# Optimization experiments

Measured on AMD Instinct MI355X. Metric: run time of the kernel, lower is better.

The kernel has to match this reference:

```python
"""Two-layer hybrid decoder trunk that interleaves gated-DeltaNet and MoBA layers.

Layer i uses token mixer (i mod 2). Layer 0 is gated DeltaNet linear attention: chunked delta rule, short causal conv on q/k/v, per-head decay. Layer 1 is MoBA block-sparse attention with rotary positions.
In every layer a single combined input projection produces the mixer's head-group inputs, a 4-head cross-attention query into 256 memory tokens, and a SiLU gate path. The gate has the width of the concatenated head outputs and multiplies them before one output projection.
Pre-RMSNorm, plain residual adds, final RMSNorm.

Inputs:  x (BATCH, SEQ, D_MODEL) f32, mem (BATCH, 256, D_MODEL) f32,
         positions (BATCH, SEQ) int32, per-layer weights.
Output:  (BATCH, SEQ, D_MODEL)
"""
import math
import jax
import jax.numpy as jnp
from jax import lax

D_MODEL = 1024
BATCH = 8
SEQ = 4096
DEPTH = 2

N_MIXERS = 2
N_MEM = 256
HEAD_DIM = 64
MIX_HEADS = 12
MEM_HEADS = 4
MIX_WIDTH = MIX_HEADS * HEAD_DIM
MEM_WIDTH = MEM_HEADS * HEAD_DIM
GATE_WIDTH = MIX_WIDTH + MEM_WIDTH
CONV_WIDTH = 4
DELTA_CHUNK = 64
MOBA_BLOCK = 256
MOBA_TOPK = 3
MOBA_QCHUNK = 32
ROPE_THETA = 10000.0
NORM_EPS = 1e-6
MASK_VALUE = -1e30
DELTA_IN = 3 * MIX_WIDTH + GATE_WIDTH + MEM_WIDTH + 2 * MIX_HEADS
MOBA_IN = 3 * MIX_WIDTH + GATE_WIDTH + MEM_WIDTH


def rmsnorm(x, g):
    xf = x.astype(jnp.float32)
    y = xf * lax.rsqrt(jnp.mean(xf * xf, axis=-1, keepdims=True) + NORM_EPS)
    return (y * g.astype(jnp.float32)).astype(x.dtype)


def l2norm(x):
    xf = x.astype(jnp.float32)
    return xf * lax.rsqrt(jnp.sum(xf * xf, axis=-1, keepdims=True) + NORM_EPS)


def apply_rope(x, positions):
    d = x.shape[-1]
    half = d // 2
    inv_freq = ROPE_THETA ** (-jnp.arange(half, dtype=jnp.float32) * (2.0 / d))
    ang = positions.astype(jnp.float32)[..., None] * inv_freq
    cos = jnp.cos(ang)[:, :, None, :]
    sin = jnp.sin(ang)[:, :, None, :]
    xf = x.astype(jnp.float32)
    x1, x2 = xf[..., :half], xf[..., half:]
    return jnp.concatenate([x1 * cos - x2 * sin, x2 * cos + x1 * sin], axis=-1).astype(x.dtype)


def causal_short_conv(x, w):
    c = x.shape[-1]
    return lax.conv_general_dilated(
        x, w.astype(x.dtype)[:, None, :], window_strides=(1,),
        padding=[(CONV_WIDTH - 1, 0)], dimension_numbers=('NWC', 'WIO', 'NWC'),
        feature_group_count=c)


def gated_delta_rule(q, k, v, log_decay, beta):
    B_, S_, H_, dk = q.shape
    dv = v.shape[-1]
    C = DELTA_CHUNK
    N = S_ // C

    def to_chunks(t):
        t = t.reshape((B_, N, C, H_) + t.shape[3:])
        return jnp.moveaxis(t, (1, 3), (0, 2))

    qc = to_chunks(q * (dk ** -0.5))
    kc = to_chunks(k)
    vc = to_chunks(v)
    gcum = jnp.cumsum(to_chunks(log_decay), axis=-1)
    bc = to_chunks(beta)
    tri_incl = jnp.tril(jnp.ones((C, C), dtype=bool))
    tri_strict = jnp.tril(jnp.ones((C, C), dtype=bool), -1)
    decay = jnp.exp(jnp.where(tri_incl, gcum[..., :, None] - gcum[..., None, :], -jnp.inf))
    kb = kc * bc[..., None]
    lower = jnp.where(tri_strict, jnp.einsum('nbhid,nbhjd->nbhij', kb, kc) * decay, 0.0)
    eye = jnp.eye(C, dtype=jnp.float32)
    rhs = jnp.concatenate([vc * bc[..., None], kb * jnp.exp(gcum)[..., None]], axis=-1)
    sol = lax.linalg.triangular_solve(eye + lower, rhs, left_side=True, lower=True,
                                      unit_diagonal=True)
    u, w = sol[..., :dv], sol[..., dv:]
    attn_intra = jnp.where(tri_incl, jnp.einsum('nbhid,nbhjd->nbhij', qc, kc) * decay, 0.0)

    def step(state, xs):
        q_i, k_i, u_i, w_i, g_i, a_i = xs
        v_new = u_i - jnp.einsum('bhcd,bhde->bhce', w_i, state)
        o = (jnp.einsum('bhcd,bhde->bhce', q_i * jnp.exp(g_i)[..., None], state)
             + jnp.einsum('bhij,bhje->bhie', a_i, v_new))
        g_last = g_i[..., -1:]
        state = (state * jnp.exp(g_last)[..., None]
                 + jnp.einsum('bhcd,bhce->bhde', k_i * jnp.exp(g_last - g_i)[..., None], v_new))
        return state, o

    s0 = jnp.zeros((B_, H_, dk, dv), jnp.float32)
    _, o = lax.scan(step, s0, (qc, kc, u, w, gcum, attn_intra))
    return jnp.moveaxis(o, (0, 2), (1, 3)).reshape(B_, S_, H_, dv)


def moba_attention(q, k, v):
    B_, S_, H_, d = q.shape
    nb = max(-(-S_ // MOBA_BLOCK), MOBA_TOPK)
    sp = nb * MOBA_BLOCK
    pad = ((0, 0), (0, sp - S_), (0, 0), (0, 0))
    kblk = jnp.moveaxis(jnp.pad(k, pad), 2, 1).reshape(B_, H_, nb, MOBA_BLOCK, d)
    vblk = jnp.moveaxis(jnp.pad(v, pad), 2, 1).reshape(B_, H_, nb, MOBA_BLOCK, d)
    kmean = jnp.mean(kblk.astype(jnp.float32), axis=3)
    nq = S_ // MOBA_QCHUNK
    qch = jnp.moveaxis(q, 2, 1).reshape(B_, H_, nq, MOBA_QCHUNK, d).transpose(2, 0, 1, 3, 4)
    scale = d ** -0.5
    bidx = jnp.arange(B_)[:, None, None]
    hidx = jnp.arange(H_)[None, :, None]
    blocks = jnp.arange(nb)

    def one_chunk(args):
        c, qc = args
        qpos = c * MOBA_QCHUNK + jnp.arange(MOBA_QCHUNK)
        own = (c * MOBA_QCHUNK) // MOBA_BLOCK
        gate = jnp.einsum('bhqd,bhnd->bhqn', qc.astype(jnp.float32), kmean)
        gate = jnp.where(blocks < own, gate, -jnp.inf)
        top_val, top_idx = lax.top_k(gate, MOBA_TOPK)
        sel_valid = jnp.isfinite(top_val)
        kown = lax.dynamic_index_in_dim(kblk, own, axis=2, keepdims=False)
        vown = lax.dynamic_index_in_dim(vblk, own, axis=2, keepdims=False)
        kpos = own * MOBA_BLOCK + jnp.arange(MOBA_BLOCK)
        causal = kpos[None, :] <= qpos[:, None]
        logit_own = jnp.einsum('bhqd,bhkd->bhqk', qc, kown).astype(jnp.float32) * scale
        logits = [jnp.where(causal, logit_own, MASK_VALUE)]
        for s in range(MOBA_TOPK):
            ks = kblk[bidx, hidx, top_idx[..., s]]
            ls = jnp.einsum('bhqd,bhqkd->bhqk', qc, ks).astype(jnp.float32) * scale
            logits.append(jnp.where(sel_valid[..., s, None], ls, MASK_VALUE))
        p = jax.nn.softmax(jnp.concatenate(logits, axis=-1), axis=-1).astype(v.dtype)
        out = jnp.einsum('bhqk,bhkd->bhqd', p[..., :MOBA_BLOCK], vown)
        for s in range(MOBA_TOPK):
            vs = vblk[bidx, hidx, top_idx[..., s]]
            ps = p[..., (s + 1) * MOBA_BLOCK:(s + 2) * MOBA_BLOCK]
            out = out + jnp.einsum('bhqk,bhqkd->bhqd', ps, vs)
        return out

    out = lax.map(one_chunk, (jnp.arange(nq), qch))
    return out.transpose(1, 0, 3, 2, 4).reshape(B_, S_, H_, d)


def memory_attention(mq, mem, mem_norm_g, w_mem_kv):
    B_, S_, _ = mq.shape
    kv = rmsnorm(mem, mem_norm_g) @ w_mem_kv
    mk, mv = jnp.split(kv, 2, axis=-1)
    mk = mk.reshape(B_, -1, MEM_HEADS, HEAD_DIM)
    mv = mv.reshape(B_, -1, MEM_HEADS, HEAD_DIM)
    q = mq.reshape(B_, S_, MEM_HEADS, HEAD_DIM)
    logits = jnp.einsum('bshd,bmhd->bhsm', q, mk).astype(jnp.float32) * (HEAD_DIM ** -0.5)
    p = jax.nn.softmax(logits, axis=-1).astype(mv.dtype)
    return jnp.einsum('bhsm,bmhd->bshd', p, mv).reshape(B_, S_, MEM_WIDTH)


def gated_output(mix, memo, z, w_out):
    y = jnp.concatenate([mix, memo.astype(mix.dtype)], axis=-1) * jax.nn.silu(z)
    return y @ w_out


def delta_layer(h, mem, norm_g, w_in, conv_w, a_log, dt_bias, o_norm, mem_norm_g, w_mem_kv, w_out):
    B_, S_, _ = h.shape
    proj = rmsnorm(h, norm_g) @ w_in
    i1 = 3 * MIX_WIDTH
    i2 = i1 + GATE_WIDTH
    i3 = i2 + MEM_WIDTH
    qkv, z, mq, ba = jnp.split(proj, [i1, i2, i3], axis=-1)
    qkv = jax.nn.silu(causal_short_conv(qkv, conv_w))
    q, k, v = [t.reshape(B_, S_, MIX_HEADS, HEAD_DIM) for t in jnp.split(qkv, 3, axis=-1)]
    b_raw, a_raw = jnp.split(ba.astype(jnp.float32), 2, axis=-1)
    beta = jax.nn.sigmoid(b_raw)
    log_decay = -jnp.exp(a_log.astype(jnp.float32)) * jax.nn.softplus(a_raw + dt_bias.astype(jnp.float32))
    o = gated_delta_rule(l2norm(q), l2norm(k), v.astype(jnp.float32), log_decay, beta)
    o = rmsnorm(o, o_norm).reshape(B_, S_, MIX_WIDTH).astype(h.dtype)
    m = memory_attention(mq, mem, mem_norm_g, w_mem_kv)
    return gated_output(o, m, z, w_out)


def moba_layer(h, mem, positions, norm_g, w_in, mem_norm_g, w_mem_kv, w_out):
    B_, S_, _ = h.shape
    proj = rmsnorm(h, norm_g) @ w_in
    q, k, v, z, mq = jnp.split(proj, [MIX_WIDTH, 2 * MIX_WIDTH, 3 * MIX_WIDTH,
                                      3 * MIX_WIDTH + GATE_WIDTH], axis=-1)
    q = apply_rope(q.reshape(B_, S_, MIX_HEADS, HEAD_DIM), positions)
    k = apply_rope(k.reshape(B_, S_, MIX_HEADS, HEAD_DIM), positions)
    v = v.reshape(B_, S_, MIX_HEADS, HEAD_DIM)
    o = moba_attention(q, k, v).reshape(B_, S_, MIX_WIDTH)
    m = memory_attention(mq, mem, mem_norm_g, w_mem_kv)
    return gated_output(o, m, z, w_out)


def setup_inputs(seed: int = 0) -> dict:
    key = jax.random.key(seed)
    ks = jax.random.split(key, 24)
    f32 = jnp.float32

    def dense(k, fan_in, fan_out):
        return jax.random.normal(k, (fan_in, fan_out), f32) * fan_in ** -0.5

    def gain(k, n):
        return 1.0 + 0.05 * jax.random.normal(k, (n,), f32)

    x = jax.random.normal(ks[0], (BATCH, SEQ, D_MODEL), f32)
    mem = jax.random.normal(ks[1], (BATCH, N_MEM, D_MODEL), f32)
    start = jax.random.randint(ks[2], (BATCH, 1), 0, 1024, dtype=jnp.int32)
    positions = start + jnp.arange(SEQ, dtype=jnp.int32)[None, :]
    dt = jnp.exp(jax.random.uniform(ks[7], (MIX_HEADS,), f32,
                                    minval=math.log(1e-3), maxval=math.log(1e-1)))
    return {
        'x': x,
        'mem': mem,
        'positions': positions,
        'norm_0': gain(ks[3], D_MODEL),
        'w_in_0': dense(ks[4], D_MODEL, DELTA_IN),
        'conv_w_0': jax.random.normal(ks[5], (CONV_WIDTH, 3 * MIX_WIDTH), f32) * CONV_WIDTH ** -0.5,
        'a_log_0': jnp.log(jax.random.uniform(ks[6], (MIX_HEADS,), f32, minval=1.0, maxval=16.0)),
        'dt_bias_0': dt + jnp.log(-jnp.expm1(-dt)),
        'o_norm_0': gain(ks[8], HEAD_DIM),
        'mem_norm_0': gain(ks[9], D_MODEL),
        'w_mem_kv_0': dense(ks[10], D_MODEL, 2 * MEM_WIDTH),
        'w_out_0': dense(ks[11], GATE_WIDTH, D_MODEL),
        'norm_1': gain(ks[12], D_MODEL),
        'w_in_1': dense(ks[13], D_MODEL, MOBA_IN),
        'mem_norm_1': gain(ks[14], D_MODEL),
        'w_mem_kv_1': dense(ks[15], D_MODEL, 2 * MEM_WIDTH),
        'w_out_1': dense(ks[16], GATE_WIDTH, D_MODEL),
        'final_norm': gain(ks[17], D_MODEL),
    }


def reference(x, mem, positions, norm_0, w_in_0, conv_w_0, a_log_0, dt_bias_0, o_norm_0,
              mem_norm_0, w_mem_kv_0, w_out_0, norm_1, w_in_1, mem_norm_1, w_mem_kv_1,
              w_out_1, final_norm):
    layers = [
        ('delta', (norm_0, w_in_0, conv_w_0, a_log_0, dt_bias_0, o_norm_0,
                   mem_norm_0, w_mem_kv_0, w_out_0)),
        ('moba', (norm_1, w_in_1, mem_norm_1, w_mem_kv_1, w_out_1)),
    ]
    h = x
    for i in range(DEPTH):
        kind, params = layers[i]
        if i % N_MIXERS == 0:
            h = h + delta_layer(h, mem, *params)
        else:
            h = h + moba_layer(h, mem, positions, *params)
    return rmsnorm(h, final_norm)
```

## Files before the change

### kernel.hip

```cpp
#include <hip/hip_runtime.h>
#include <hip/hip_cooperative_groups.h>
#include <hip/hip_bf16.h>
#include <cstdio>
#include <cstdint>
#include <cmath>
namespace pg8 {
#define PG8_LAS __attribute__((address_space(3)))
typedef unsigned short bf16_t;
typedef short bf16x8 __attribute__((ext_vector_type(8)));
typedef float f32x4 __attribute__((ext_vector_type(4)));
typedef unsigned u32x4 __attribute__((ext_vector_type(4)));
constexpr int BM = 256, BK = 64, HALF = 128, HTB = HALF * BK * 2  , STAGE_BYTES = 8 * HTB, NXCD = 8, WGM = 8;

__host__ __device__ __forceinline__ int lds_byte(int r, int c) { const int st = (r >> 4) * 2 + (c >> 5), rr = r & 15, cc = c & 31, ob = rr * 64 + cc * 2; return st * 1024 + (ob ^ (((ob >> 9) & 1) << 5)); }
__host__ __device__ __forceinline__ void stage_rc(int b, int& R, int& C) { const int st = b / 1024, sb = b % 1024, swz = sb ^ (((sb >> 9) & 1) << 5); R = (st >> 1) * 16 + swz / 64; C = (st & 1) * 32 + (swz % 64) / 2; }
__host__ __device__ __forceinline__ int perm32(int rho) { const int n = rho >> 4, i = rho & 15; return 8 * (i >> 2) + 4 * n + (i & 3); }

struct Unit { int pm, pn; };
struct Gemm { const bf16_t* A; const bf16_t* Bt; int M, N, K; };
__device__ __forceinline__ unsigned cvt_pk_bf16(float lo, float hi) { unsigned r; asm volatile("v_cvt_pk_bf16_f32 %0, %1, %2" : "=v"(r) : "v"(lo), "v"(hi)); return r; }
typedef float f32x2 __attribute__((ext_vector_type(2)));
template <class Epi, class Sched, bool ALIGN_EPI = false, bool SP2 = false>
__device__ __forceinline__ void gemm_phase(PG8_LAS unsigned char* lds, const Gemm g, const Sched& S, const Epi& E, const int wave_s) {
    int lane_ = __builtin_amdgcn_mbcnt_hi(~0u, __builtin_amdgcn_mbcnt_lo(~0u, 0u)); asm volatile("" : "+v"(lane_)); const int tid = wave_s * 64 + lane_; const int wid = wave_s, lane = tid & 63, wr = wid >> 2, wc = wid & 3, fr = lane & 15, fq = lane >> 4;
// ... 399 lines not shown
__device__ __forceinline__ float dppf(float v, const int ctrl_dummy);
#define DPP_ADD(v, ctrl) ((v) + __builtin_bit_cast(float, __builtin_amdgcn_update_dpp(0, __builtin_bit_cast(int, (v)), (ctrl), 0xf, 0xf, true)))
__device__ __forceinline__ float row8_sum(float v) { v = DPP_ADD(v, 0xB1); v = DPP_ADD(v, 0x4E); v = DPP_ADD(v, 0x141); return v; }
__device__ __forceinline__ float row16_sum(float v) { v = row8_sum(v); v = DPP_ADD(v, 0x140); return v; }
__device__ __forceinline__ float wave_sum(float v) {
    v = row16_sum(v); const int vi = __builtin_bit_cast(int, v);
    return (__builtin_bit_cast(float, __builtin_amdgcn_readlane(vi, 0)) + __builtin_bit_cast(float, __builtin_amdgcn_readlane(vi, 16))) + (__builtin_bit_cast(float, __builtin_amdgcn_readlane(vi, 32)) + __builtin_bit_cast(float, __builtin_amdgcn_readlane(vi, 48)));
}
__device__ __forceinline__ float silu_f(float x) { return x * __builtin_amdgcn_rcpf(1.f + __expf(-x)); }
__device__ const float ROPE_INVF[32] = {1.000000000e+00f, 7.498942614e-01f, 5.623413324e-01f, 4.216965139e-01f, 3.162277639e-01f, 2.371373773e-01f, 1.778279394e-01f, 1.333521307e-01f, 1.000000015e-01f, 7.498941571e-02f, 5.623413250e-02f, 4.216965288e-02f, 3.162277490e-02f, 2.371373773e-02f, 1.778279431e-02f, 1.333521493e-02f, 9.999999776e-03f, 7.498941850e-03f, 5.623413250e-03f, 4.216964822e-03f, 3.162277630e-03f, 2.371373586e-03f, 1.778279431e-03f, 1.333521446e-03f, 1.000000047e-03f, 7.498942432e-04f, 5.623413017e-04f, 4.216965172e-04f, 3.162277571e-04f, 2.371373703e-04f, 1.778279402e-04f, 1.333521504e-04f};

struct OrderX {
    int nM, nN, nwg, G, c, nextra;
    __device__ void init(int nM_, int nN_, int G_, int c_, int nextra_) { nM = nM_; nN = nN_; nwg = nM * nN; G = G_; c = c_; nextra = nextra_; }
    __device__ bool next(int i, pg8::Unit& u) const {
        const long L = (long)i * G + c; if (L >= nwg + nextra) return false;
        if (L >= nwg) { const int e = (int)L - nwg, layer = e >> 4; u.pm = 128 + 8 * layer + ((e & 15) >> 1); u.pn = 15 + 2 * layer + (e & 1); return true; }
        int wgid = (int)L; { const int q = nwg / pg8::NXCD, r = nwg % pg8::NXCD, xcd = wgid % pg8::NXCD, off = wgid / pg8::NXCD; wgid = (xcd < r ? xcd * (q + 1) : r * (q + 1) + (xcd - r) * q) + off; }
        const int nig = pg8::WGM * nN, gid = wgid / nig, fm = gid * pg8::WGM, gsz = (nM - fm) < pg8::WGM ? (nM - fm) : pg8::WGM;
        u.pm = fm + ((wgid % nig) % gsz); u.pn = (wgid % nig) / gsz; return true;
    }
    __device__ __forceinline__ void a_ready(const pg8::Unit&) const {}
    __device__ __forceinline__ void done(const pg8::Unit&) const {}
};
struct EpiIn0 {
    static constexpr bool PERM = true, AFTER_DRAIN = false;
    bf16 *QKV, *Z, *MQ, *MKV; float* BA;
    __device__ __forceinline__ void operator()(const f32x4 (&acc)[2][2][4][2], const pg8::Unit& u, int wr, int wc, int fr_in, int fq_in) const {
        int fr = fr_in, fq = fq_in; asm volatile("" : "+v"(fr), "+v"(fq));
        const int pm = u.pm, pn = u.pn; bf16* base = QKV; int ld = 2304, colt = pn * 256, rowt = pm * 256; float sc = 1.f; bool isba = false;
        if (pm < 128) {
            if (pn < 9) {}
            else if (pn < 13) { base = Z; ld = 1024; colt = (pn - 9) * 256; }
            else if (pn == 13) { base = MQ; ld = 256; colt = 0; sc = C2; }
            else isba = true;
        } else { const int layer = (pm - 128) >> 3; base = MKV + (size_t)layer * (MROWS * 512); ld = 512; colt = (pn - 15 - 2 * layer) * 256; rowt = (pm - 128 - 8 * layer) * 256; }
        const int row0 = rowt + wr * 64 + fr, col0 = colt + wc * 32 + 8 * fq;
        if (!isba) {
#pragma unroll
            for (int ai = 0; ai < 2; ++ai)
#pragma unroll
                for (int m = 0; m < 4; ++m) { bf16* rowp = base + (unsigned)((row0 + ai * 128 + m * 16) * ld + col0);
#pragma unroll
                    for (int bj = 0; bj < 2; ++bj) { const f32x4 v0 = acc[ai][bj][m][0] * sc, v1 = acc[ai][bj][m][1] * sc; v4u w; w.x = pk2(v0[0], v0[1]); w.y = pk2(v0[2], v0[3]); w.z = pk2(v1[0], v1[1]); w.w = pk2(v1[2], v1[3]);
                        *(v4u*)(rowp + bj * 128) = w; } }
        } else if (wc == 0) {
#pragma unroll
            for (int ai = 0; ai < 2; ++ai)
#pragma unroll
                for (int m = 0; m < 4; ++m) { float* p = BA + (unsigned)((row0 + ai * 128 + m * 16) * 32 + 8 * fq); *(f32x4*)p = acc[ai][0][m][0]; *(f32x4*)(p + 4) = acc[ai][0][m][1]; }
        }
    }
};
struct EpiIn1 {
    static constexpr bool PERM = true, AFTER_DRAIN = false;
    bf16 *QKV, *Z, *MQ; const float* RT; float* KSUM;
    __device__ __forceinline__ void operator()(const f32x4 (&acc)[2][2][4][2], const pg8::Unit& u, int wr, int wc, int fr_in, int fq_in) const {
        int fr = fr_in, fq = fq_in, pm = u.pm, pn = u.pn; asm volatile("" : "+v"(fr), "+v"(fq), "+s"(pm), "+s"(pn));
        if (pn >= 3 && pn < 6) {
            bf16* base = QKV + (size_t)M * 768; const int colt = (pn - 3) * 256;
            const int row0 = pm * 256 + wr * 64 + fr, col0 = colt + wc * 32 + 8 * fq, i0 = (wc & 1) * 16 + 4 * fq;
#pragma unroll
            for (int bj = 0; bj < 2; ++bj) { float cs[8];
#pragma unroll
                for (int e = 0; e < 8; ++e) cs[e] = 0.f;
#pragma unroll
                for (int ai = 0; ai < 2; ++ai)
#pragma unroll
                    for (int m = 0; m < 4; ++m) { const int row = row0 + ai * 128 + m * 16;
                        const f32x4 t0 = *(const f32x4*)(RT + (unsigned)(row * 64 + 2 * i0)), t1 = *(const f32x4*)(RT + (unsigned)(row * 64 + 2 * i0 + 4));
                        const f32x4 v0 = acc[ai][bj][m][0], v1 = acc[ai][bj][m][1]; float o[8];
                        o[0] = v0[0] * t0[0] - v0[1] * t0[1]; o[1] = v0[1] * t0[0] + v0[0] * t0[1]; o[2] = v0[2] * t0[2] - v0[3] * t0[3]; o[3] = v0[3] * t0[2] + v0[2] * t0[3];
                        o[4] = v1[0] * t1[0] - v1[1] * t1[1]; o[5] = v1[1] * t1[0] + v1[0] * t1[1]; o[6] = v1[2] * t1[2] - v1[3] * t1[3]; o[7] = v1[3] * t1[2] + v1[2] * t1[3];
#pragma unroll
                        for (int e = 0; e < 8; ++e) cs[e] += o[e];
                        v4u w; w.x = pk2(o[0], o[1]); w.y = pk2(o[2], o[3]); w.z = pk2(o[4], o[5]); w.w = pk2(o[6], o[7]);
                        *(v4u*)(base + (unsigned)(row * 768 + col0 + bj * 128)) = w;
                        asm volatile("" ::: "memory"); }
#pragma unroll
                for (int e = 0; e < 8; ++e) { const float sm = row16_sum(cs[e]); if (fr == 0) atomicAdd(KSUM + (unsigned)(pm * 768 + colt + bj * 128 + wc * 32 + 8 * fq + e), sm); }
            }
        } else {
            bf16* base; int ld = 768, colt; float sc = 1.f;
            if (pn < 9) { const int t = pn / 3; base = QKV + (size_t)t * M * 768; colt = (pn - 3 * t) * 256; }
            else if (pn < 13) { base = Z; ld = 1024; colt = (pn - 9) * 256; }
            else { base = MQ; ld = 256; colt = 0; sc = C2; }
            const int row0 = pm * 256 + wr * 64 + fr, col0 = colt + wc * 32 + 8 * fq;
#pragma unroll
            for (int ai = 0; ai < 2; ++ai)
#pragma unroll
                for (int m = 0; m < 4; ++m) { bf16* rowp = base + (unsigned)((row0 + ai * 128 + m * 16) * ld + col0);
#pragma unroll
                    for (int bj = 0; bj < 2; ++bj) { const f32x4 v0 = acc[ai][bj][m][0] * sc, v1 = acc[ai][bj][m][1] * sc; v4u w; w.x = pk2(v0[0], v0[1]); w.y = pk2(v0[2], v0[3]); w.z = pk2(v1[0], v1[1]); w.w = pk2(v1[2], v1[3]);
                        *(v4u*)(rowp + bj * 128) = w; } }
        }
    }
};
__device__ __forceinline__ void p6b_rope(LAS unsigned char* lds, int G, bf16* K, const float* __restrict__ RT, float* KSUM, const int wave_s) {
    int lane_ = __builtin_amdgcn_mbcnt_hi(~0u, __builtin_amdgcn_mbcnt_lo(~0u, 0u)); asm volatile("" : "+v"(lane_)); const int tid = wave_s * 64 + lane_;
    LAS float* red = (LAS float*)lds;
    for (int u = blockIdx.x; u < 256; u += G) {
        const int pm = u >> 1, ch = u & 1;
        float cs[8];
#pragma unroll
        for (int e = 0; e < 8; ++e) cs[e] = 0.f;
        const int cc = tid % 48, rg = tid / 48, col = 384 * ch + 8 * cc, i0 = ((col & 63) >> 1);
        if (tid < 384) {
#pragma unroll 4
            for (int rr = 0; rr < 32; ++rr) { const int row = pm * 256 + rg * 32 + rr; v4u* p = (v4u*)(K + (unsigned)(row * 768 + col)); const v4u w = *p;
                const f32x4 t0 = *(const f32x4*)(RT + (unsigned)(row * 64 + 2 * i0)), t1 = *(const f32x4*)(RT + (unsigned)(row * 64 + 2 * i0 + 4)); float o[8];
                { const float a = bflo(w.x), b = bfhi(w.x); o[0] = a * t0[0] - b * t0[1]; o[1] = b * t0[0] + a * t0[1]; }
                { const float a = bflo(w.y), b = bfhi(w.y); o[2] = a * t0[2] - b * t0[3]; o[3] = b * t0[2] + a * t0[3]; }
                { const float a = bflo(w.z), b = bfhi(w.z); o[4] = a * t1[0] - b * t1[1]; o[5] = b * t1[0] + a * t1[1]; }
                { const float a = bflo(w.w), b = bfhi(w.w); o[6] = a * t1[2] - b * t1[3]; o[7] = b * t1[2] + a * t1[3]; }
#pragma unroll
                for (int e = 0; e < 8; ++e) cs[e] += o[e];
                v4u y; y.x = pk2(o[0], o[1]); y.y = pk2(o[2], o[3]); y.z = pk2(o[4], o[5]); y.w = pk2(o[6], o[7]); *p = y; }
#pragma unroll
            for (int e = 0; e < 8; ++e) red[rg * 384 + cc * 8 + e] = cs[e];
        }
        __syncthreads();
        if (tid < 384) { float s = 0.f;
#pragma unroll
            for (int g8 = 0; g8 < 8; ++g8) s += red[g8 * 384 + tid];
            KSUM[(unsigned)(pm * 768 + 384 * ch + tid)] = s; }
        __syncthreads();
    }
}
template <bool RESID_BF16> struct EpiOutB {
    static constexpr bool PERM = true, AFTER_DRAIN = false;
    const void* resid; bf16* hb;
    __device__ __forceinline__ void operator()(const f32x4 (&acc)[2][2][4][2], const pg8::Unit& u, int wr, int wc, int fr_in, int fq_in) const {
        int fr = fr_in, fq = fq_in, pm = u.pm, pn = u.pn; asm volatile("" : "+v"(fr), "+v"(fq), "+s"(pm), "+s"(pn));
        const int row0 = pm * 256 + wr * 64 + fr, col0 = pn * 256 + wc * 32 + 8 * fq;
#pragma unroll
        for (int ai = 0; ai < 2; ++ai)
#pragma unroll
            for (int m = 0; m < 4; ++m) { const unsigned off = (unsigned)((row0 + ai * 128 + m * 16) * DM + col0);
#pragma unroll
                for (int bj = 0; bj < 2; ++bj) { f32x4 r0, r1;
                    if (RESID_BF16) { const v4u rb = *(const v4u*)((const bf16*)resid + off + bj * 128); r0 = (f32x4){bflo(rb.x), bfhi(rb.x), bflo(rb.y), bfhi(rb.y)}; r1 = (f32x4){bflo(rb.z), bfhi(rb.z), bflo(rb.w), bfhi(rb.w)}; }
                    else { r0 = *(const f32x4*)((const float*)resid + off + bj * 128); r1 = *(const f32x4*)((const float*)resid + off + bj * 128 + 4); }
                    const f32x4 h0 = r0 + acc[ai][bj][m][0], h1 = r1 + acc[ai][bj][m][1]; v4u w; w.x = pk2(h0[0], h0[1]); w.y = pk2(h0[2], h0[3]); w.z = pk2(h1[0], h1[1]); w.w = pk2(h1[2], h1[3]);
                    *(v4u*)(hb + off + bj * 128) = w; } }
    }
};
struct EpiOut {
    static constexpr bool PERM = true, AFTER_DRAIN = false;
    const float* resid; float* out;
    __device__ __forceinline__ void operator()(const f32x4 (&acc)[2][2][4][2], const pg8::Unit& u, int wr, int wc, int fr_in, int fq_in) const {
        int fr = fr_in, fq = fq_in; asm volatile("" : "+v"(fr), "+v"(fq));
        const int row0 = u.pm * 256 + wr * 64 + fr, col0 = u.pn * 256 + wc * 32 + 8 * fq;
#pragma unroll
        for (int ai = 0; ai < 2; ++ai)
#pragma unroll
            for (int m = 0; m < 4; ++m) { const unsigned off = (unsigned)((row0 + ai * 128 + m * 16) * DM + col0);
#pragma unroll
                for (int bj = 0; bj < 2; ++bj) { const f32x4 r0 = *(const f32x4*)(resid + off + bj * 128), r1 = *(const f32x4*)(resid + off + bj * 128 + 4);
                    *(f32x4*)(out + off + bj * 128) = r0 + acc[ai][bj][m][0]; *(f32x4*)(out + off + bj * 128 + 4) = r1 + acc[ai][bj][m][1]; } }
    }
};
struct EpiOutN {
    static constexpr bool PERM = true, AFTER_DRAIN = false;
    const float* resid; float* out; const float* gain; bf16* XN; float* PS;
    __device__ __forceinline__ void operator()(const f32x4 (&acc)[2][2][4][2], const pg8::Unit& u, int wr, int wc, int fr_in, int fq_in) const {
        int fr = fr_in, fq = fq_in; asm volatile("" : "+v"(fr), "+v"(fq));
        const int row0 = u.pm * 256 + wr * 64 + fr, col0 = u.pn * 256 + wc * 32 + 8 * fq;
        f32x4 gv[2][2];
#pragma unroll
        for (int bj = 0; bj < 2; ++bj) { gv[bj][0] = *(const f32x4*)(gain + col0 + bj * 128); gv[bj][1] = *(const f32x4*)(gain + col0 + bj * 128 + 4); }
#pragma unroll
        for (int ai = 0; ai < 2; ++ai)
#pragma unroll
            for (int m = 0; m < 4; ++m) { const int row = row0 + ai * 128 + m * 16; const unsigned off = (unsigned)(row * DM + col0); float ss = 0.f;
#pragma unroll
                for (int bj = 0; bj < 2; ++bj) { const f32x4 r0 = *(const f32x4*)(resid + off + bj * 128), r1 = *(const f32x4*)(resid + off + bj * 128 + 4);
                    const f32x4 h0 = r0 + acc[ai][bj][m][0], h1 = r1 + acc[ai][bj][m][1];
                    *(f32x4*)(out + off + bj * 128) = h0; *(f32x4*)(out + off + bj * 128 + 4) = h1;
                    ss += (h0[0] * h0[0] + h0[1] * h0[1]) + (h0[2] * h0[2] + h0[3] * h0[3]) + (h1[0] * h1[0] + h1[1] * h1[1]) + (h1[2] * h1[2] + h1[3] * h1[3]);
                    const f32x4 y0 = h0 * gv[bj][0], y1 = h1 * gv[bj][1]; v4u w; w.x = pk2(y0[0], y0[1]); w.y = pk2(y0[2], y0[3]); w.z = pk2(y1[0], y1[1]); w.w = pk2(y1[2], y1[3]);
                    *(v4u*)(XN + off + bj * 128) = w; }
// ... 321 lines not shown
                for (int ks = 0; ks < 2; ++ks) a = __builtin_amdgcn_mfma_f32_16x16x32_bf16(*(const LAS bf16x8*)(sb + SC_KDT + dt * 2304 + ks * 64 + fo), vb[ks], a, 0, 0, 0);
                S[dt] = a; }
        }
        LBAR();
    }
    if (wid >= 4) SC_EPI(63);
    LBAR();
#undef SC_LOAD
#undef SC_STORE
#undef SC_EPI
}
constexpr int PTR_OFF = 161792;
#define GAS __attribute__((address_space(1)))
__device__ __forceinline__ GAS void* ldp(LAS unsigned char* lds, int k) {
    asm volatile("" ::: "memory");
    const LAS unsigned* t = (const LAS unsigned*)(lds + PTR_OFF) + 2 * k; unsigned lo = t[0], hi = t[1];
    lo = __builtin_amdgcn_readfirstlane(lo); hi = __builtin_amdgcn_readfirstlane(hi);
    return (GAS void*)(((unsigned long long)hi << 32) | lo);
}
#define x_ ((const float*)(GAS const float*)ldp(lds, 0))
#define mem_ ((const float*)(GAS const float*)ldp(lds, 1))
#define positions_ ((const int*)(GAS const int*)ldp(lds, 2))
#define norm_0_ ((const float*)(GAS const float*)ldp(lds, 3))
#define w_in_0_ ((const float*)(GAS const float*)ldp(lds, 4))
#define conv_w_ ((const float*)(GAS const float*)ldp(lds, 5))
#define a_log_ ((const float*)(GAS const float*)ldp(lds, 6))
#define dt_bias_ ((const float*)(GAS const float*)ldp(lds, 7))
#define o_norm_ ((const float*)(GAS const float*)ldp(lds, 8))
#define mem_norm_0_ ((const float*)(GAS const float*)ldp(lds, 9))
#define w_mkv_0_ ((const float*)(GAS const float*)ldp(lds, 10))
#define w_out_0_ ((const float*)(GAS const float*)ldp(lds, 11))
#define norm_1_ ((const float*)(GAS const float*)ldp(lds, 12))
#define w_in_1_ ((const float*)(GAS const float*)ldp(lds, 13))
#define mem_norm_1_ ((const float*)(GAS const float*)ldp(lds, 14))
#define w_mkv_1_ ((const float*)(GAS const float*)ldp(lds, 15))
#define w_out_1_ ((const float*)(GAS const float*)ldp(lds, 16))
#define final_norm_ ((const float*)(GAS const float*)ldp(lds, 17))
#define out_ ((float*)(GAS float*)ldp(lds, 18))
#define KSUM_ ((float*)(GAS float*)((GAS unsigned char*)ldp(lds, 19) + WS_KSUM))
#define GL_ ((float*)(GAS float*)((GAS unsigned char*)ldp(lds, 19) + WS_GL))
#define WCAT0_ ((bf16*)(GAS bf16*)((GAS unsigned char*)ldp(lds, 19) + WS_WCAT0))
#define WOUT0_ ((bf16*)(GAS bf16*)((GAS unsigned char*)ldp(lds, 19) + WS_WOUT0))
#define WIN1_ ((bf16*)(GAS bf16*)((GAS unsigned char*)ldp(lds, 19) + WS_WIN1))
#define WOUT1_ ((bf16*)(GAS bf16*)((GAS unsigned char*)ldp(lds, 19) + WS_WOUT1))
#define RT_ ((float*)(GAS float*)((GAS unsigned char*)ldp(lds, 19) + WS_ROPE))
#define ACAT_ ((bf16*)(GAS bf16*)((GAS unsigned char*)ldp(lds, 19) + WS_ACAT))
#define MKV_ ((bf16*)(GAS bf16*)((GAS unsigned char*)ldp(lds, 19) + WS_MKV))
#define QKV_ ((bf16*)(GAS bf16*)((GAS unsigned char*)ldp(lds, 19) + WS_QKV))
#define Zb_ ((bf16*)(GAS bf16*)((GAS unsigned char*)ldp(lds, 19) + WS_Z))
#define MQ_ ((bf16*)(GAS bf16*)((GAS unsigned char*)ldp(lds, 19) + WS_MQ))
#define BA_ ((float*)(GAS float*)((GAS unsigned char*)ldp(lds, 19) + WS_BA))
#define PS_ ((float*)(GAS float*)((GAS unsigned char*)ldp(lds, 19) + WS_PS))
#define H1B_ ((bf16*)(GAS bf16*)((GAS unsigned char*)ldp(lds, 19) + WS_DU))
#define H2B_ ((bf16*)(GAS bf16*)((GAS unsigned char*)ldp(lds, 19) + WS_ACAT))
#define DW_ ((bf16*)(GAS bf16*)((GAS unsigned char*)ldp(lds, 19) + WS_DW))
#define DU_ ((bf16*)(GAS bf16*)((GAS unsigned char*)ldp(lds, 19) + WS_DU))
#define DA_ ((bf16*)(GAS bf16*)((GAS unsigned char*)ldp(lds, 19) + WS_DA))
#define DQG_ ((bf16*)(GAS bf16*)ldp(lds, 18))
#define DKDT_ ((bf16*)((GAS bf16*)ldp(lds, 18) + (size_t)NUNIT_D * 4096))
#define Q1_ (QKV_)
#define K1_ (QKV_ + (size_t)M * 768)
#define V1_ (QKV_ + (size_t)2 * M * 768)
__device__ __forceinline__ void mem_attn_unit(int u, int layer, LAS unsigned char* lds, char* shm, const int wave_s) {
    const int qb = u & 15, hm = (u >> 4) & 3, b = u >> 6; const size_t r0 = (size_t)b * SEQ + (size_t)qb * 256;
    GAS unsigned char* ws_ = (GAS unsigned char*)ldp(lds, 19);
    const attn_body::bf16* Kh = (const attn_body::bf16*)(GAS attn_body::bf16*)(ws_ + WS_MKV) + (size_t)layer * MROWS * 512 + (size_t)b * NMEM * 512 + hm * 64;
    attn_body::attn_unit<8, 0, 256, 512, 1024>(4, (const attn_body::bf16*)(GAS attn_body::bf16*)(ws_ + WS_MQ) + r0 * 256 + hm * 64, Kh, Kh + 256,
                               (attn_body::bf16*)(GAS attn_body::bf16*)(ws_ + WS_Z) + r0 * 1024 + 768 + hm * 64, nullptr, 0, shm, wave_s);
}
__device__ __forceinline__ void moba_attn_unit(int bh, int qb, LAS unsigned char* lds, char* shm, const int wave_s, const bool dry = false) {
    const int b = bh / 12, h = bh - 12 * b; const size_t r0 = (size_t)b * SEQ + (size_t)qb * 256;
    GAS unsigned char* ws_ = (GAS unsigned char*)ldp(lds, 19);
    const attn_body::bf16* qkv_ = (const attn_body::bf16*)(GAS attn_body::bf16*)(ws_ + WS_QKV);
    attn_body::attn_unit<8, 1, 768, 768, 1024>(4 * (qb + 1), qkv_ + r0 * 768 + h * 64, qkv_ + (size_t)M * 768 + (size_t)b * SEQ * 768 + h * 64, qkv_ + (size_t)2 * M * 768 + (size_t)b * SEQ * 768 + h * 64,
                               (attn_body::bf16*)(GAS attn_body::bf16*)(ws_ + WS_Z) + r0 * 1024 + h * 64, (const float*)(GAS float*)(ws_ + WS_KSUM) + (size_t)b * 16 * 768 + h * 64, qb, shm, wave_s, dry,
                               (const float*)(GAS float*)(ws_ + WS_ROPE) + r0 * 64);
}
#define XB_TMO      128
#define XB_XCNT(j)  (256  + 64 * (j))
#define XB_XSUB(j)  (1280 + 64 * (j))
#define XB_XGEN(j)  (2304 + 64 * (j))
#define XB_TOP      3328
#define XB_TOPGEN   3392
#define XCD_BAR_WORDS 3456
#define XB_SPIN_CAP (1u << 18)

__device__ __forceinline__ unsigned xb_ld(unsigned* p)              { return __hip_atomic_load(p, __ATOMIC_RELAXED, __HIP_MEMORY_SCOPE_AGENT); }
__device__ __forceinline__ unsigned xb_add(unsigned* p, unsigned v) { return __hip_atomic_fetch_add(p, v, __ATOMIC_RELAXED, __HIP_MEMORY_SCOPE_AGENT); }
__device__ __forceinline__ unsigned xb_xcc_id() { return (unsigned)__builtin_amdgcn_s_getreg((3 << 11) | 20) & 0xFu; }
#define XB_SPIN(cond, bar) do { unsigned _sp = 0; while (cond) { __builtin_amdgcn_s_sleep(1); \
    if ((++_sp & 255u) == 0u) { if (xb_ld(&(bar)[XB_TMO])) break; if (_sp > XB_SPIN_CAP) { atomicAdd(&(bar)[XB_TMO], 1u); break; } } } } while (0)

struct XcdBarrier {
    unsigned* bar; unsigned x;
    volatile LAS unsigned* st;
};

__device__ __forceinline__ XcdBarrier xcd_barrier_post(unsigned* bar, volatile LAS unsigned* st) {
    XcdBarrier b; b.bar = bar; b.x = xb_xcc_id(); b.st = st;
    if (threadIdx.x == 0) (void)xb_add(&bar[XB_XCNT(b.x)], 1u);
    return b;
}
__device__ __forceinline__ void xcd_barrier_complete(unsigned* bar, unsigned x, unsigned& nloc, unsigned& nx) {
    const unsigned G = gridDim.x * gridDim.y * gridDim.z;
    unsigned sum, cnt, mine, sp = 0u;
    for (;;) {
        sum = 0u; cnt = 0u; mine = 0u;
// ... 101 lines not shown
        for (int m = gw; m < MROWS; m += NGW) rms_row_to_bf16(mem_ + (size_t)m * DM, mem_norm_0_, ACAT_ + (size_t)(M + m) * DM, mem_norm_1_, ACAT_ + (size_t)(M + MROWS + m) * DM, lane);
        for (int i = bid * NTHREADS + tid; i < M * 32; i += G * NTHREADS) { const int row = i >> 5, f = i & 31;
            const double ang = (double)positions_[row] * (double)ROPE_INVF[f]; double rv = ang * 0.15915494309189535; rv -= __builtin_rint(rv); const float rf = (float)rv;
            RT_[2 * (size_t)i] = __builtin_amdgcn_cosf(rf); RT_[2 * (size_t)i + 1] = __builtin_amdgcn_sinf(rf); }
    }
#endif
#endif
    xcd_barrier(xbar);
    if (G > (1 << 24)) grid.sync();

#ifndef SKIP_P1
    {
        pg8::Gemm g{ACAT_, WCAT0_, M + 2 * MROWS, N_IN0P + 1024, DM}; OrderX S; S.init(128, 15, G, bid, 32);
        EpiIn0 E{QKV_, Zb_, MQ_, MKV_, BA_};
        pg8::gemm_phase<EpiIn0, OrderX, true, true>(lds, g, S, E, wave_s);
    }
#ifdef DUP_GEMMS
    xcd_barrier(xbar);
    {
        pg8::Gemm g{ACAT_, WCAT0_, M + 2 * MROWS, N_IN0P + 1024, DM}; OrderX S; S.init(128, 15, G, bid, 32);
        EpiIn0 E{QKV_, Zb_, MQ_, MKV_, BA_};
        pg8::gemm_phase<EpiIn0, OrderX, true, true>(lds, g, S, E, wave_s);
    }
#endif
#endif
    xcd_barrier(xbar);

#ifndef SKIP_P2
#ifdef DUP_P2
    p2_delta_prep(lds, G, QKV_, BA_, conv_w_, a_log_, dt_bias_, DQG_, DKDT_, DW_, DU_, DA_, GL_, wave_s, DUP_P2);
    xcd_barrier(xbar);
#endif
    p2_delta_prep(lds, G, QKV_, BA_, conv_w_, a_log_, dt_bias_, DQG_, DKDT_, DW_, DU_, DA_, GL_, wave_s);
#endif
    xcd_barrier(xbar);

#ifndef SKIP_P3
    {
        const int nscan = G < 96 ? G : 96;
#ifdef DUP_P3
        if (bid < nscan) { for (int sq = bid; sq < 96; sq += nscan) p3_scan(lds, sq, DQG_, DKDT_, DW_, DU_, DA_, GL_, Zb_, o_norm_, wave_s, false); }
        xcd_barrier(xbar);
#endif
        if (bid < nscan) { for (int sq = bid; sq < 96; sq += nscan) p3_scan(lds, sq, DQG_, DKDT_, DW_, DU_, DA_, GL_, Zb_, o_norm_, wave_s); }
        const int u0 = (G > 96) ? (bid >= 96 ? bid - 96 : 512) : bid, ustep = (G > 96) ? G - 96 : G;
        for (int u = u0; u < 512; u += ustep) mem_attn_unit(u, 0, lds, (char*)lds_raw, wave_s);
    }
#endif
    xcd_barrier(xbar);

#ifndef SKIP_P4
    {
        pg8::Gemm g{Zb_, WOUT0_, M, DM, DM}; OrderX S; S.init(128, 4, G, bid, 0);
        EpiOutB<false> E{x_, H1B_};
        pg8::gemm_phase<EpiOutB<false>, OrderX, true, true>(lds, g, S, E, wave_s);
    }
#ifdef DUP_GEMMS
    xcd_barrier(xbar);
    {
        pg8::Gemm g{Zb_, WOUT0_, M, DM, DM}; OrderX S; S.init(128, 4, G, bid, 0);
        EpiOutB<false> E{x_, H1B_};
        pg8::gemm_phase<EpiOutB<false>, OrderX, true, true>(lds, g, S, E, wave_s);
    }
#endif
#endif
    xcd_barrier(xbar);

#ifndef SKIP_P5
    { FRESH_IDS(); int m = gw; for (; m + NGW < M; m += 2 * NGW) rms_row2_bf16in<true>(H1B_ + (size_t)m * DM, H1B_ + (size_t)(m + NGW) * DM, norm_1_, ACAT_ + (size_t)m * DM, ACAT_ + (size_t)(m + NGW) * DM, lane);
      if (m < M) rms_row2_bf16in<true>(H1B_ + (size_t)m * DM, H1B_ + (size_t)m * DM, norm_1_, ACAT_ + (size_t)m * DM, ACAT_ + (size_t)m * DM, lane); }
#endif
    xcd_barrier(xbar);

#ifndef SKIP_P6
    {
        pg8::Gemm g{ACAT_, WIN1_, M, N_IN1, DM}; OrderX S; S.init(128, 14, G, bid, 0);
        EpiIn1 E{QKV_, Zb_, MQ_, RT_, KSUM_};
        pg8::gemm_phase<EpiIn1, OrderX, true, true>(lds, g, S, E, wave_s);
    }
#ifdef DUP_GEMMS
    xcd_barrier(xbar);
    {
        pg8::Gemm g{ACAT_, WIN1_, M, N_IN1, DM}; OrderX S; S.init(128, 14, G, bid, 0);
        EpiIn1 E{QKV_, Zb_, MQ_, RT_, KSUM_};
        pg8::gemm_phase<EpiIn1, OrderX, true, true>(lds, g, S, E, wave_s);
    }
#endif
#endif
    xcd_barrier(xbar);


#ifndef SKIP_P7
    {
        const int npair = (768 - vcu + G - 1) / G;
#ifdef DUP_P7
        for (int i = 0; i < 2 * npair; ++i) { const int p = vcu + (i >> 1) * G, bh = p >> 3, s = p & 7;
            moba_attn_unit(bh, (i & 1) ? s : 15 - s, lds, (char*)lds_raw, wave_s, true); }
        xcd_barrier(xbar);
#endif
        for (int i = 0; i < 2 * npair; ++i) { const int p = vcu + (i >> 1) * G, bh = p >> 3, s = p & 7;
            moba_attn_unit(bh, (i & 1) ? s : 15 - s, lds, (char*)lds_raw, wave_s); }
        for (int u = vcu; u < 512; u += G) mem_attn_unit(u, 1, lds, (char*)lds_raw, wave_s);
    }
#endif
    xcd_barrier(xbar);

#ifndef SKIP_P8
    {
        pg8::Gemm g{Zb_, WOUT1_, M, DM, DM}; OrderX S; S.init(128, 4, G, bid, 0);
        EpiOutB<true> E{H1B_, H2B_};
        pg8::gemm_phase<EpiOutB<true>, OrderX, true, true>(lds, g, S, E, wave_s);
    }
#endif
    xcd_barrier(xbar);

#ifdef DUP_SYNC
    for (int i_ = 0; i_ < 20; ++i_) xcd_barrier(xbar);
#endif
#ifndef SKIP_P9
    { FRESH_IDS(); int m = gw; for (; m + NGW < M; m += 2 * NGW) rms_row2_bf16in<false>(H2B_ + (size_t)m * DM, H2B_ + (size_t)(m + NGW) * DM, final_norm_, out_ + (size_t)m * DM, out_ + (size_t)(m + NGW) * DM, lane);
      if (m < M) rms_row2_bf16in<false>(H2B_ + (size_t)m * DM, H2B_ + (size_t)m * DM, final_norm_, out_ + (size_t)m * DM, out_ + (size_t)m * DM, lane); }
#endif
}

extern "C" void kernel_launch(void* const* d_in, const int* in_sizes, int n_in, void* d_out, int out_size, void* d_ws, size_t ws_size, hipStream_t stream) {
    static int grid = 0;
    if (grid == 0) {
        if (n_in != 18 || out_size != M * DM || ws_size < WS_END) { fprintf(stderr, "kernel_launch: unexpected shapes (n_in %d, out %d, ws %zu)\n", n_in, out_size, ws_size); grid = -1; return; }
        int dev = 0, cus = 0, per_cu = 0;
        hipGetDevice(&dev); hipDeviceGetAttribute(&cus, hipDeviceAttributeMultiprocessorCount, dev);
        if (hipFuncSetAttribute((const void*)hybrid_fwd, hipFuncAttributeMaxDynamicSharedMemorySize, LDS_BYTES) != hipSuccess) { fprintf(stderr, "kernel_launch: hipFuncSetAttribute failed\n"); grid = -1; return; }
        if (hipOccupancyMaxActiveBlocksPerMultiprocessor(&per_cu, (const void*)hybrid_fwd, NTHREADS, LDS_BYTES) != hipSuccess || per_cu < 1) { fprintf(stderr, "kernel_launch: occupancy query says %d\n", per_cu); per_cu = 1; }
        (void)hipGetLastError();
        grid = cus * 1;
    }
    if (grid < 0) return;
    if (hipMemsetAsync((char*)d_ws + WS_BAR, 0, 16384, stream) != hipSuccess) { fprintf(stderr, "kernel_launch: memset failed\n"); return; }
    Args a{};
    for (int i = 0; i < 18; ++i) a.in[i] = (const float*)d_in[i];
    a.out = (float*)d_out; a.ws = (unsigned char*)d_ws;
    void* kargs[] = {&a};
    hipError_t e = hipLaunchCooperativeKernel((const void*)hybrid_fwd, dim3(grid), dim3(NTHREADS), kargs, LDS_BYTES, stream);
    if (e != hipSuccess) fprintf(stderr, "kernel_launch: cooperative launch failed: %s (grid %d)\n", hipGetErrorString(e), grid);
}
```

Baseline: 1.406 ms.

## Fuse layer-1 pre-RMSNorm into out-proj and in-proj GEMM epilogues

The layer-0 output projection epilogue now adds the residual, multiplies by the norm gain, writes the un-normalized bf16 activation, and stores per-row partial sums of squares. The layer-1 input projection applies the per-row rstd in its epilogue. The layer-1 output projection rebuilds the residual by dividing the stored activation by the gain. This removes the separate RMSNorm pass and one grid barrier, at the cost of an extra LDS reduction in the epilogue and bf16 rounding of the gain-scaled residual, plus reliance on nonzero gains.

```diff
diff --git a/kernel.hip b/kernel.hip
--- a/kernel.hip
+++ b/kernel.hip
@@ -475,11 +475,20 @@
         }
     }
 };
+__device__ __forceinline__ float row_rstd(const float* PS, int row) {
+    const f32x4 p = *(const f32x4*)(PS + (unsigned)(row * 4));
+    return rsqrtf(((p[0] + p[1]) + (p[2] + p[3])) * (1.f / DM) + EPS);
+}
 struct EpiIn1 {
     static constexpr bool PERM = true, AFTER_DRAIN = false;
-    bf16 *QKV, *Z, *MQ; const float* RT; float* KSUM;
+    bf16 *QKV, *Z, *MQ; const float* RT; float* KSUM; const float* PS;
     __device__ __forceinline__ void operator()(const f32x4 (&acc)[2][2][4][2], const pg8::Unit& u, int wr, int wc, int fr_in, int fq_in) const {
         int fr = fr_in, fq = fq_in, pm = u.pm, pn = u.pn; asm volatile("" : "+v"(fr), "+v"(fq), "+s"(pm), "+s"(pn));
+        float rsr[2][4];
+#pragma unroll
+        for (int ai = 0; ai < 2; ++ai)
+#pragma unroll
+            for (int m = 0; m < 4; ++m) rsr[ai][m] = row_rstd(PS, pm * 256 + wr * 64 + fr + ai * 128 + m * 16);
         if (pn >= 3 && pn < 6) {
             bf16* base = QKV + (size_t)M * 768; const int colt = (pn - 3) * 256;
             const int row0 = pm * 256 + wr * 64 + fr, col0 = colt + wc * 32 + 8 * fq, i0 = (wc & 1) * 16 + 4 * fq;
@@ -492,7 +501,8 @@
 #pragma unroll
                     for (int m = 0; m < 4; ++m) { const int row = row0 + ai * 128 + m * 16;
                         const f32x4 t0 = *(const f32x4*)(RT + (unsigned)(row * 64 + 2 * i0)), t1 = *(const f32x4*)(RT + (unsigned)(row * 64 + 2 * i0 + 4));
-                        const f32x4 v0 = acc[ai][bj][m][0], v1 = acc[ai][bj][m][1]; float o[8];
+                        const float rs = rsr[ai][m];
+                        const f32x4 v0 = acc[ai][bj][m][0] * rs, v1 = acc[ai][bj][m][1] * rs; float o[8];
                         o[0] = v0[0] * t0[0] - v0[1] * t0[1]; o[1] = v0[1] * t0[0] + v0[0] * t0[1]; o[2] = v0[2] * t0[2] - v0[3] * t0[3]; o[3] = v0[3] * t0[2] + v0[2] * t0[3];
                         o[4] = v1[0] * t1[0] - v1[1] * t1[1]; o[5] = v1[1] * t1[0] + v1[0] * t1[1]; o[6] = v1[2] * t1[2] - v1[3] * t1[3]; o[7] = v1[3] * t1[2] + v1[2] * t1[3];
 #pragma unroll
@@ -512,10 +522,11 @@
 #pragma unroll
             for (int ai = 0; ai < 2; ++ai)
 #pragma unroll
-                for (int m = 0; m < 4; ++m) { bf16* rowp = base + (unsigned)((row0 + ai * 128 + m * 16) * ld + col0);
-#pragma unroll
-                    for (int bj = 0; bj < 2; ++bj) { const f32x4 v0 = acc[ai][bj][m][0] * sc, v1 = acc[ai][bj][m][1] * sc; v4u w; w.x = pk2(v0[0], v0[1]); w.y = pk2(v0[2], v0[3]); w.z = pk2(v1[0], v1[1]); w.w = pk2(v1[2], v1[3]);
-                        *(v4u*)(rowp + bj * 128) = w; } }
+                for (int m = 0; m < 4; ++m) { const int row = row0 + ai * 128 + m * 16; bf16* rowp = base + (unsigned)(row * ld + col0); const float rs = rsr[ai][m] * sc;
+#pragma unroll
+                    for (int bj = 0; bj < 2; ++bj) { const f32x4 v0 = acc[ai][bj][m][0] * rs, v1 = acc[ai][bj][m][1] * rs; v4u w; w.x = pk2(v0[0], v0[1]); w.y = pk2(v0[2], v0[3]); w.z = pk2(v1[0], v1[1]); w.w = pk2(v1[2], v1[3]);
+                        *(v4u*)(rowp + bj * 128) = w; }
+                    if (m & 1) asm volatile("" ::: "memory"); }
         }
     }
 };
@@ -550,6 +561,57 @@
         __syncthreads();
     }
 }
+struct EpiOutG {
+    static constexpr bool PERM = true, AFTER_DRAIN = false;
+    const float* resid; const float* gain; bf16* XN; float* PS; LAS float* xl;
+    __device__ __forceinline__ void operator()(const f32x4 (&acc)[2][2][4][2], const pg8::Unit& u, int wr, int wc_in, int fr_in, int fq_in) const {
+        int fr = fr_in, fq = fq_in, wc = wc_in, pm = u.pm, pn = u.pn; asm volatile("" : "+v"(fr), "+v"(fq), "+s"(pm), "+s"(pn), "+s"(wc));
+        const int row0 = pm * 256 + wr * 64 + fr, col0 = pn * 256 + wc * 32 + 8 * fq;
+        f32x4 gv[2][2];
+#pragma unroll
+        for (int bj = 0; bj < 2; ++bj) { gv[bj][0] = *(const f32x4*)(gain + col0 + bj * 128); gv[bj][1] = *(const f32x4*)(gain + col0 + bj * 128 + 4); }
+#pragma unroll
+        for (int ai = 0; ai < 2; ++ai)
+#pragma unroll
+            for (int m = 0; m < 4; ++m) { const int row = row0 + ai * 128 + m * 16; const unsigned off = (unsigned)(row * DM + col0); float ss = 0.f;
+#pragma unroll
+                for (int bj = 0; bj < 2; ++bj) { const f32x4 r0 = *(const f32x4*)(resid + off + bj * 128), r1 = *(const f32x4*)(resid + off + bj * 128 + 4);
+                    const f32x4 h0 = r0 + acc[ai][bj][m][0], h1 = r1 + acc[ai][bj][m][1];
+                    ss += ((h0[0] * h0[0] + h0[1] * h0[1]) + (h0[2] * h0[2] + h0[3] * h0[3])) + ((h1[0] * h1[0] + h1[1] * h1[1]) + (h1[2] * h1[2] + h1[3] * h1[3]));
+                    const f32x4 y0 = h0 * gv[bj][0], y1 = h1 * gv[bj][1]; v4u w; w.x = pk2(y0[0], y0[1]); w.y = pk2(y0[2], y0[3]); w.z = pk2(y1[0], y1[1]); w.w = pk2(y1[2], y1[3]);
+                    *(v4u*)(XN + off + bj * 128) = w; }
+                ss += __shfl_xor(ss, 16); ss += __shfl_xor(ss, 32);
+                if (fq == 0) xl[(wr * 4 + wc) * 128 + ai * 64 + m * 16 + fr] = ss;
+                if (m & 1) asm volatile("" ::: "memory"); }
+        asm volatile("s_waitcnt lgkmcnt(0)\n\ts_barrier" ::: "memory");
+        { const int ln = fq * 16 + fr; if (ln < 32) { const int rsl = wc * 32 + ln;
+              const float tot = (xl[(wr * 4 + 0) * 128 + rsl] + xl[(wr * 4 + 1) * 128 + rsl]) + (xl[(wr * 4 + 2) * 128 + rsl] + xl[(wr * 4 + 3) * 128 + rsl]);
+              const int row = pm * 256 + (rsl >> 6) * 128 + wr * 64 + (rsl & 63); PS[(unsigned)(row * 4 + pn)] = tot; } }
+        asm volatile("s_waitcnt lgkmcnt(0)\n\ts_barrier" ::: "memory");
+    }
+};
+struct EpiOutR {
+    static constexpr bool PERM = true, AFTER_DRAIN = false;
+    const bf16* XN; const float* gain; bf16* hb;
+    __device__ __forceinline__ void operator()(const f32x4 (&acc)[2][2][4][2], const pg8::Unit& u, int wr, int wc, int fr_in, int fq_in) const {
+        int fr = fr_in, fq = fq_in, pm = u.pm, pn = u.pn; asm volatile("" : "+v"(fr), "+v"(fq), "+s"(pm), "+s"(pn));
+        const int row0 = pm * 256 + wr * 64 + fr, col0 = pn * 256 + wc * 32 + 8 * fq;
+        f32x4 gi[2][2];
+#pragma unroll
+        for (int bj = 0; bj < 2; ++bj)
+#pragma unroll
+            for (int t = 0; t < 2; ++t) { const f32x4 g = *(const f32x4*)(gain + col0 + bj * 128 + 4 * t); gi[bj][t] = (f32x4){__builtin_amdgcn_rcpf(g[0]), __builtin_amdgcn_rcpf(g[1]), __builtin_amdgcn_rcpf(g[2]), __builtin_amdgcn_rcpf(g[3])}; }
+#pragma unroll
+        for (int ai = 0; ai < 2; ++ai)
+#pragma unroll
+            for (int m = 0; m < 4; ++m) { const unsigned off = (unsigned)((row0 + ai * 128 + m * 16) * DM + col0);
+#pragma unroll
+                for (int bj = 0; bj < 2; ++bj) { const v4u rb = *(const v4u*)(XN + off + bj * 128);
+                    const f32x4 r0 = (f32x4){bflo(rb.x), bfhi(rb.x), bflo(rb.y), bfhi(rb.y)} * gi[bj][0], r1 = (f32x4){bflo(rb.z), bfhi(rb.z), bflo(rb.w), bfhi(rb.w)} * gi[bj][1];
+                    const f32x4 h0 = r0 + acc[ai][bj][m][0], h1 = r1 + acc[ai][bj][m][1]; v4u w; w.x = pk2(h0[0], h0[1]); w.y = pk2(h0[2], h0[3]); w.z = pk2(h1[0], h1[1]); w.w = pk2(h1[2], h1[3]);
+                    *(v4u*)(hb + off + bj * 128) = w; } }
+    }
+};
 template <bool RESID_BF16> struct EpiOutB {
     static constexpr bool PERM = true, AFTER_DRAIN = false;
     const void* resid; bf16* hb;
@@ -977,7 +1039,7 @@
 #define BA_ ((float*)(GAS float*)((GAS unsigned char*)ldp(lds, 19) + WS_BA))
 #define PS_ ((float*)(GAS float*)((GAS unsigned char*)ldp(lds, 19) + WS_PS))
 #define H1B_ ((bf16*)(GAS bf16*)((GAS unsigned char*)ldp(lds, 19) + WS_DU))
-#define H2B_ ((bf16*)(GAS bf16*)((GAS unsigned char*)ldp(lds, 19) + WS_ACAT))
+#define H2B_ ((bf16*)(GAS bf16*)((GAS unsigned char*)ldp(lds, 19) + WS_DU))
 #define DW_ ((bf16*)(GAS bf16*)((GAS unsigned char*)ldp(lds, 19) + WS_DW))
 #define DU_ ((bf16*)(GAS bf16*)((GAS unsigned char*)ldp(lds, 19) + WS_DU))
 #define DA_ ((bf16*)(GAS bf16*)((GAS unsigned char*)ldp(lds, 19) + WS_DA))
@@ -1185,37 +1247,32 @@
 #ifndef SKIP_P4
     {
         pg8::Gemm g{Zb_, WOUT0_, M, DM, DM}; OrderX S; S.init(128, 4, G, bid, 0);
-        EpiOutB<false> E{x_, H1B_};
-        pg8::gemm_phase<EpiOutB<false>, OrderX, true, true>(lds, g, S, E, wave_s);
+        EpiOutG E{x_, norm_1_, ACAT_, PS_, (LAS float*)(lds + 131072)};
+        pg8::gemm_phase<EpiOutG, OrderX, true, true>(lds, g, S, E, wave_s);
     }
 #ifdef DUP_GEMMS
     xcd_barrier(xbar);
     {
         pg8::Gemm g{Zb_, WOUT0_, M, DM, DM}; OrderX S; S.init(128, 4, G, bid, 0);
-        EpiOutB<false> E{x_, H1B_};
-        pg8::gemm_phase<EpiOutB<false>, OrderX, true, true>(lds, g, S, E, wave_s);
+        EpiOutG E{x_, norm_1_, ACAT_, PS_, (LAS float*)(lds + 131072)};
+        pg8::gemm_phase<EpiOutG, OrderX, true, true>(lds, g, S, E, wave_s);
     }
 #endif
 #endif
     xcd_barrier(xbar);
 
-#ifndef SKIP_P5
-    { FRESH_IDS(); int m = gw; for (; m + NGW < M; m += 2 * NGW) rms_row2_bf16in<true>(H1B_ + (size_t)m * DM, H1B_ + (size_t)(m + NGW) * DM, norm_1_, ACAT_ + (size_t)m * DM, ACAT_ + (size_t)(m + NGW) * DM, lane);
-      if (m < M) rms_row2_bf16in<true>(H1B_ + (size_t)m * DM, H1B_ + (size_t)m * DM, norm_1_, ACAT_ + (size_t)m * DM, ACAT_ + (size_t)m * DM, lane); }
-#endif
-    xcd_barrier(xbar);
 
 #ifndef SKIP_P6
     {
         pg8::Gemm g{ACAT_, WIN1_, M, N_IN1, DM}; OrderX S; S.init(128, 14, G, bid, 0);
-        EpiIn1 E{QKV_, Zb_, MQ_, RT_, KSUM_};
+        EpiIn1 E{QKV_, Zb_, MQ_, RT_, KSUM_, PS_};
         pg8::gemm_phase<EpiIn1, OrderX, true, true>(lds, g, S, E, wave_s);
     }
 #ifdef DUP_GEMMS
     xcd_barrier(xbar);
     {
         pg8::Gemm g{ACAT_, WIN1_, M, N_IN1, DM}; OrderX S; S.init(128, 14, G, bid, 0);
-        EpiIn1 E{QKV_, Zb_, MQ_, RT_, KSUM_};
+        EpiIn1 E{QKV_, Zb_, MQ_, RT_, KSUM_, PS_};
         pg8::gemm_phase<EpiIn1, OrderX, true, true>(lds, g, S, E, wave_s);
     }
 #endif
@@ -1241,8 +1298,8 @@
 #ifndef SKIP_P8
     {
         pg8::Gemm g{Zb_, WOUT1_, M, DM, DM}; OrderX S; S.init(128, 4, G, bid, 0);
-        EpiOutB<true> E{H1B_, H2B_};
-        pg8::gemm_phase<EpiOutB<true>, OrderX, true, true>(lds, g, S, E, wave_s);
+        EpiOutR E{ACAT_, norm_1_, H2B_};
+        pg8::gemm_phase<EpiOutR, OrderX, true, true>(lds, g, S, E, wave_s);
     }
 #endif
     xcd_barrier(xbar);
```

New measurement: 1.369 ms. 1.03x faster.
